# Performance work log

Hardware: AMD Instinct MI355X
Metric: run time of the kernel (lower is better)

Reference implementation:

```python
"""Hybrid chunk-causal streaming-encoder layer with Hymba-style parallel head groups.

One layer = pre-RMSNorm -> single combined input projection whose columns are
partitioned between a GLA head group (gated linear attention, chunked scan) and an
MLA head group (multi-head latent attention with low-rank KV and a decoupled rotary
key, QK-norm, block-causal chunk mask) -> concatenation of both groups' head outputs
-> single output projection -> residual; then pre-RMSNorm -> squared-ReLU MLP -> residual.

Inputs:  x (BATCH, SEQ, D_MODEL) float32, positions (BATCH, SEQ) int32 (absolute stream
         positions used by the rotary key/query part), plus per-layer parameters.
Output:  (BATCH, SEQ, D_MODEL).
"""
import jax
import jax.numpy as jnp
from jax import lax

D_MODEL = 1024
BATCH = 2
SEQ = 8192
DEPTH = 1

CHUNK = 64
QBLOCK = 128
EPS = 1e-6

GLA_HEADS = 4
GLA_DK = 64
GLA_DV = 128
GLA_GATE_RANK = 16
GLA_GATE_NORMALIZER = 16.0
GLA_LOG_GATE_MIN = -1.0

MLA_HEADS = 8
MLA_Q_RANK = 256
MLA_KV_RANK = 128
MLA_NOPE = 64
MLA_ROPE = 32
MLA_V = 64
ROPE_BASE = 10000.0

GLA_QK_W = GLA_HEADS * GLA_DK
GLA_V_W = GLA_HEADS * GLA_DV
D_PROJ = 2 * GLA_QK_W + 2 * GLA_V_W + GLA_GATE_RANK + MLA_Q_RANK + MLA_KV_RANK + MLA_ROPE
D_MIX = GLA_V_W + MLA_HEADS * MLA_V

D_FF = 4 * D_MODEL


def _rmsnorm(x, g):
    xf = x.astype(jnp.float32)
    y = xf * lax.rsqrt(jnp.mean(xf * xf, axis=-1, keepdims=True) + EPS)
    return (y * g.astype(jnp.float32)).astype(x.dtype)


def _proj_split_points():
    widths = (GLA_QK_W, GLA_QK_W, GLA_V_W, GLA_GATE_RANK, GLA_V_W, MLA_Q_RANK, MLA_KV_RANK)
    pts, acc = [], 0
    for w in widths:
        acc += w
        pts.append(acc)
    return pts


def _gla_chunked(q, k, v, log_a):
    """Gated linear attention S_t = diag(a_t) S_{t-1} + k_t^T v_t, o_t = q_t S_t,
    computed chunkwise (chunk = CHUNK). q, k, log_a: (B,S,H,DK); v: (B,S,H,DV)."""
    b_, s_, h_, dk = q.shape
    dv = v.shape[-1]
    n = s_ // CHUNK

    def to_chunks(t):
        return t.astype(jnp.float32).reshape(b_, n, CHUNK, h_, t.shape[-1]).transpose(0, 3, 1, 2, 4)

    q, k, v, log_a = to_chunks(q), to_chunks(k), to_chunks(v), to_chunks(log_a)
    cum = jnp.cumsum(log_a, axis=3)
    q_dec = q * (dk ** -0.5) * jnp.exp(cum)
    k_inv = k * jnp.exp(-cum)
    causal = jnp.tril(jnp.ones((CHUNK, CHUNK), dtype=bool))
    scores = jnp.where(causal, jnp.einsum('bhncd,bhnjd->bhncj', q_dec, k_inv), 0.0)
    o_intra = jnp.einsum('bhncj,bhnjv->bhncv', scores, v)

    cum_last = cum[:, :, :, -1, :]
    k_to_end = k * jnp.exp(cum_last[:, :, :, None, :] - cum)
    chunk_kv = jnp.einsum('bhncd,bhncv->bhndv', k_to_end, v)

    def step(state, inp):
        decay, kv = inp
        return jnp.exp(decay)[..., None] * state + kv, state

    init = jnp.zeros((b_, h_, dk, dv), jnp.float32)
    _, prev = lax.scan(step, init, (jnp.moveaxis(cum_last, 2, 0), jnp.moveaxis(chunk_kv, 2, 0)))
    prev = jnp.moveaxis(prev, 0, 2)
    o = o_intra + jnp.einsum('bhncd,bhndv->bhncv', q_dec, prev)
    return o.transpose(0, 2, 3, 1, 4).reshape(b_, s_, h_, dv)


def _rope_tables(positions):
    inv_freq = ROPE_BASE ** (-jnp.arange(0, MLA_ROPE, 2, dtype=jnp.float32) / MLA_ROPE)
    ang = positions.astype(jnp.float32)[..., None] * inv_freq
    return jnp.cos(ang)[:, :, None, :], jnp.sin(ang)[:, :, None, :]


def _apply_rope(x, cos, sin):
    half = MLA_ROPE // 2
    xf = x.astype(jnp.float32)
    x1, x2 = xf[..., :half], xf[..., half:]
    return jnp.concatenate([x1 * cos - x2 * sin, x1 * sin + x2 * cos], axis=-1).astype(x.dtype)


def _chunk_causal_attention(q, k, v):
    """Softmax attention with block-causal chunk mask, swept over QBLOCK-query blocks.
    q, k: (B,S,H,DQK); v: (B,S,H,DV) -> (B,S,H*DV)."""
    b_, s_, h_, dqk = q.shape
    dv = v.shape[-1]
    nb = s_ // QBLOCK
    scale = dqk ** -0.5
    qb = q.reshape(b_, nb, QBLOCK, h_, dqk).transpose(1, 0, 3, 2, 4)
    kh = k.transpose(0, 2, 1, 3)
    vh = v.transpose(0, 2, 1, 3)
    key_chunk = jnp.arange(s_) // CHUNK

    def one_block(args):
        q_blk, blk = args
        s = jnp.einsum('bhqd,bhkd->bhqk', q_blk, kh, preferred_element_type=jnp.float32) * scale
        q_chunk = (blk * QBLOCK + jnp.arange(QBLOCK)) // CHUNK
        mask = key_chunk[None, :] <= q_chunk[:, None]
        p = jax.nn.softmax(jnp.where(mask, s, -1e30), axis=-1)
        return jnp.einsum('bhqk,bhkv->bhqv', p.astype(vh.dtype), vh)

    out = lax.map(one_block, (qb, jnp.arange(nb)))
    return out.transpose(1, 0, 3, 2, 4).reshape(b_, s_, h_ * dv)


def setup_inputs(seed: int = 0) -> dict:
    key = jax.random.key(seed)
    ks = jax.random.split(key, 20)
    f32 = jnp.float32

    def w(k, shape, fan_in):
        return jax.random.normal(k, shape, f32) * fan_in ** -0.5

    def gain(k, shape):
        return 1.0 + 0.05 * jax.random.normal(k, shape, f32)

    x = jax.random.normal(ks[0], (BATCH, SEQ, D_MODEL), f32)
    offset = jax.random.randint(ks[1], (BATCH, 1), 0, 64, dtype=jnp.int32) * CHUNK
    positions = (offset + jnp.arange(SEQ, dtype=jnp.int32)[None, :]).astype(jnp.int32)
    return {
        'x': x,
        'positions': positions,
        'attn_norm': gain(ks[2], (DEPTH, D_MODEL)),
        'w_in': w(ks[3], (DEPTH, D_MODEL, D_PROJ), D_MODEL),
        'w_gate_up': w(ks[4], (DEPTH, GLA_GATE_RANK, GLA_QK_W), GLA_GATE_RANK),
        'b_gate': 0.1 * jax.random.normal(ks[5], (DEPTH, GLA_QK_W), f32),
        'gla_out_norm': gain(ks[6], (DEPTH, GLA_DV)),
        'q_a_norm': gain(ks[7], (DEPTH, MLA_Q_RANK)),
        'w_uq': w(ks[8], (DEPTH, MLA_Q_RANK, MLA_HEADS * (MLA_NOPE + MLA_ROPE)), MLA_Q_RANK),
        'kv_a_norm': gain(ks[9], (DEPTH, MLA_KV_RANK)),
        'w_ukv': w(ks[10], (DEPTH, MLA_KV_RANK, MLA_HEADS * (MLA_NOPE + MLA_V)), MLA_KV_RANK),
        'q_head_norm': gain(ks[11], (DEPTH, MLA_NOPE + MLA_ROPE)),
        'k_head_norm': gain(ks[12], (DEPTH, MLA_NOPE + MLA_ROPE)),
        'w_out': w(ks[13], (DEPTH, D_MIX, D_MODEL), D_MIX),
        'mlp_norm': gain(ks[14], (DEPTH, D_MODEL)),
        'w_up': w(ks[15], (DEPTH, D_MODEL, D_FF), D_MODEL),
        'w_down': w(ks[16], (DEPTH, D_FF, D_MODEL), D_FF),
    }


def reference(x, positions, attn_norm, w_in, w_gate_up, b_gate, gla_out_norm, q_a_norm, w_uq,
              kv_a_norm, w_ukv, q_head_norm, k_head_norm, w_out, mlp_norm, w_up, w_down):
    b_, s_, _ = x.shape
    cos, sin = _rope_tables(positions)
    split_pts = _proj_split_points()
    for l in range(DEPTH):
        h = _rmsnorm(x, attn_norm[l])
        z = h @ w_in[l]
        zq, zk, zv, zgate, zg, zcq, zckv, zkpe = jnp.split(z, split_pts, axis=-1)

        gq = zq.reshape(b_, s_, GLA_HEADS, GLA_DK)
        gk = zk.reshape(b_, s_, GLA_HEADS, GLA_DK)
        gv = zv.reshape(b_, s_, GLA_HEADS, GLA_DV)
        gate_logit = (zgate @ w_gate_up[l] + b_gate[l]).astype(jnp.float32)
        log_a = jnp.maximum(jax.nn.log_sigmoid(gate_logit) / GLA_GATE_NORMALIZER, GLA_LOG_GATE_MIN)
        log_a = log_a.reshape(b_, s_, GLA_HEADS, GLA_DK)
        o_gla = _gla_chunked(gq, gk, gv, log_a).astype(x.dtype)
        o_gla = _rmsnorm(o_gla, gla_out_norm[l]) * jax.nn.silu(zg.reshape(b_, s_, GLA_HEADS, GLA_DV))
        o_gla = o_gla.reshape(b_, s_, GLA_V_W)

        q = (_rmsnorm(zcq, q_a_norm[l]) @ w_uq[l]).reshape(b_, s_, MLA_HEADS, MLA_NOPE + MLA_ROPE)
        kv = (_rmsnorm(zckv, kv_a_norm[l]) @ w_ukv[l]).reshape(b_, s_, MLA_HEADS, MLA_NOPE + MLA_V)
        k_nope, v = kv[..., :MLA_NOPE], kv[..., MLA_NOPE:]
        k_pe = jnp.broadcast_to(zkpe[:, :, None, :], (b_, s_, MLA_HEADS, MLA_ROPE))
        k = jnp.concatenate([k_nope, k_pe], axis=-1)
        q = _rmsnorm(q, q_head_norm[l])
        k = _rmsnorm(k, k_head_norm[l])
        q = jnp.concatenate([q[..., :MLA_NOPE], _apply_rope(q[..., MLA_NOPE:], cos, sin)], axis=-1)
        k = jnp.concatenate([k[..., :MLA_NOPE], _apply_rope(k[..., MLA_NOPE:], cos, sin)], axis=-1)
        o_mla = _chunk_causal_attention(q, k, v)

        x = x + jnp.concatenate([o_gla, o_mla], axis=-1) @ w_out[l]

        h = _rmsnorm(x, mlp_norm[l])
        x = x + jnp.square(jax.nn.relu(h @ w_up[l])) @ w_down[l]
    return x
```

## Files before the change

kernel.hip:

```cpp
#include <hip/hip_runtime.h>
#include <cstdio>
#include <cstdint>
#ifndef DUP_MASK
#define DUP_MASK 0u
#endif
#define DUPL(k) (((DUP_MASK) >> (k)) & 1u)

constexpr int BATCH = 2, SEQ = 8192, DM = 1024, M = BATCH * SEQ;
constexpr int DPROJ = 1968, NZ = 2048, DFF = 4096;
constexpr int GH = 4, GDK = 64, GDV = 128, GRANK = 16, NCH = SEQ / 64;
constexpr int MH = 8, QRANK = 256, KVRANK = 128, NOPE = 64, ROPE = 32, MV = 64, DQK = 96;
constexpr float EPS = 1e-6f;
constexpr float QSCALE = 0.10206207261596577f * 1.4426950408889634f;
constexpr int ZC_Q = 0, ZC_K = 256, ZC_V = 512, ZC_G = 1024, ZC_CQ = 1536, ZC_CKV = 1792, ZC_KPE = 1920, ZC_GATE = 1952;
__host__ __device__ __forceinline__ size_t ztile(size_t r, int c) { return ((r >> 4) * 64 + (size_t)(c >> 5)) * 512 + (r & 15) * 32 + (c & 31); }

constexpr size_t MiB = 1u << 20;
constexpr size_t WS_CTL = 0;
constexpr size_t WS_WIN = 1 * MiB, WS_WUQ = 5 * MiB, WS_WUKV = 6 * MiB, WS_WO = 7 * MiB, WS_WUP = 9 * MiB, WS_WDN = 17 * MiB;
constexpr size_t WS_SSQ = 25 * MiB, WS_DEC = 512 * 1024, WS_COS = 26 * MiB, WS_SIN = 27 * MiB;
constexpr size_t CTL_ZERO_BYTES = 64 * 1024;
constexpr size_t WS_SSQQ = 5 * MiB + 512 * 1024, WS_SSQKV = 5 * MiB + 768 * 1024, WS_SSQPE = 6 * MiB + 512 * 1024;
constexpr size_t WS_A = 28 * MiB;
constexpr size_t WS_B = 60 * MiB;
// ... 25 lines not shown
    const float* q_a_norm; const float* w_uq; const float* kv_a_norm; const float* w_ukv; const float* q_head_norm; const float* k_head_norm;
    const float* w_out; const float* mlp_norm; const float* w_up; const float* w_down;
    float* out; unsigned char* ws;
};
constexpr int NT = 512;

__device__ __forceinline__ int win_src_col(int n) {
    if (n < 1024) return n;
    if (n < 1536) return n - 1024 + 1040;
    if (n < 1792) return n - 1536 + 1552;
    if (n < 1920) return n - 1792 + 1808;
    if (n < 1952) return n - 1920 + 1936;
    if (n < 1968) return n - 1952 + 1024;
    return -1;
}
struct MapWin { __device__ __forceinline__ int operator()(int n) const { return win_src_col(n); } };
struct MapUq  { __device__ __forceinline__ int operator()(int n) const { const int h = n >> 7, j = n & 127; return j < DQK ? h * DQK + j : -1; } };
struct MapId  { __device__ __forceinline__ int operator()(int n) const { return n; } };
template <bool GAIN, class CMap>
__device__ __forceinline__ void p0_transpose_item(const float* W, int K, int Nsrc, int N, bf16* WT, const float* kgain, float* scr, int item, int lane, const CMap& cmap) {
    const int nblk = N / 32, kb = item / nblk, nb = item % nblk, k0 = 64 * kb, n0 = 32 * nb;
    const int sc = cmap(n0 + (lane & 31)); const float keep = sc >= 0 ? 1.f : 0.f; const int scc = sc >= 0 ? sc : 0;
    const float* wp = W + (size_t)(k0 + (lane >> 5)) * Nsrc + scc;
    float v[32];
#pragma unroll
    for (int i = 0; i < 32; ++i) v[i] = wp[(size_t)(2 * i) * Nsrc];
#pragma unroll
    for (int i = 0; i < 32; ++i) { const int kk = 2 * i + (lane >> 5); float t = v[i] * keep; if (GAIN) t *= kgain[k0 + kk]; scr[kk * 33 + (lane & 31)] = t; }
    asm volatile("s_waitcnt lgkmcnt(0)" ::: "memory");
    const int c = lane & 7;
#pragma unroll
    for (int j = 0; j < 4; ++j) { const int n = (lane >> 3) + 8 * j; const float* s = scr + (8 * c) * 33 + n;
        u32x4 o; o.x = pk2(s[0 * 33], s[1 * 33]); o.y = pk2(s[2 * 33], s[3 * 33]); o.z = pk2(s[4 * 33], s[5 * 33]); o.w = pk2(s[6 * 33], s[7 * 33]);
        *(u32x4*)(WT + ((size_t)((n0 + n) >> 4) * (K >> 5) + ((k0 + 8 * c) >> 5)) * 512 + ((n0 + n) & 15) * 32 + ((k0 + 8 * c) & 31)) = o; }
    asm volatile("s_waitcnt lgkmcnt(0)" ::: "memory");
}
__device__ __forceinline__ void p0_prologue(const Ctx& C, float* lds) {
    const size_t gt = (size_t)blockIdx.x * NT + otid(), GT = (size_t)gridDim.x * NT;
    bf16* win = (bf16*)(C.ws + WS_WIN); bf16* wuq = (bf16*)(C.ws + WS_WUQ); bf16* wukv = (bf16*)(C.ws + WS_WUKV);
    bf16* wo = (bf16*)(C.ws + WS_WO); bf16* wup = (bf16*)(C.ws + WS_WUP); bf16* wdn = (bf16*)(C.ws + WS_WDN);
    {   const int lane_ = otid() & 63, wv = otid() >> 6; float* scr = lds + wv * (64 * 33 + 32);
        const int gw_ = (int)(gt >> 6), NGW_ = (int)(GT >> 6);
        constexpr int I_IN = (DM / 64) * (NZ / 32), I_UQ = (QRANK / 64) * (1024 / 32), I_UKV = (KVRANK / 64) * (1024 / 32), I_O = (DM / 64) * (DM / 32), I_UP = (DM / 64) * (DFF / 32), I_DN = (DFF / 64) * (DM / 32);
        constexpr int NITEMS = I_IN + I_UQ + I_UKV;
        (void)wo; (void)wup; (void)wdn; (void)I_O; (void)I_UP; (void)I_DN;
        for (int it = gw_; it < NITEMS; it += NGW_) {
            int r = it;
            if (r < I_IN) { p0_transpose_item<false>(C.w_in, DM, DPROJ, NZ, win, nullptr, scr, r, lane_, MapWin{}); continue; } r -= I_IN;
            if (r < I_UQ) { p0_transpose_item<true>(C.w_uq, QRANK, MH * DQK, 1024, wuq, C.q_a_norm, scr, r, lane_, MapUq{}); continue; } r -= I_UQ;
            p0_transpose_item<true>(C.w_ukv, KVRANK, 1024, 1024, wukv, C.kv_a_norm, scr, r, lane_, MapId{});
        }
    }
    const int lane = otid() & 63; const int gw = (int)(gt >> 6), NGW = (int)(GT >> 6);
    bf16* XN = (bf16*)(C.ws + WS_A); float* COS = (float*)(C.ws + WS_COS); float* SIN = (float*)(C.ws + WS_SIN);
    f32x4 gn[4];
#pragma unroll
    for (int j = 0; j < 4; ++j) gn[j] = ((const f32x4*)C.attn_norm)[lane + 64 * j];
    for (int m = gw; m < M; m += 2 * NGW) {
        const int m2 = m + NGW;
        const f32x4* xa = (const f32x4*)(C.x + (size_t)m * DM) + lane; const f32x4* xb = (const f32x4*)(C.x + (size_t)(m2 < M ? m2 : m) * DM) + lane;
        f32x4 va[4], vb[4]; float sa = 0.f, sb = 0.f;
#pragma unroll
        for (int j = 0; j < 4; ++j) { va[j] = xa[64 * j]; vb[j] = xb[64 * j]; }
#pragma unroll
        for (int j = 0; j < 4; ++j) { sa += (va[j].x * va[j].x + va[j].y * va[j].y) + (va[j].z * va[j].z + va[j].w * va[j].w); sb += (vb[j].x * vb[j].x + vb[j].y * vb[j].y) + (vb[j].z * vb[j].z + vb[j].w * vb[j].w); }
        const float ra = rsqrtf(wave_sum(sa) * (1.f / DM) + EPS), rb = rsqrtf(wave_sum(sb) * (1.f / DM) + EPS);
        u32x2* oa = (u32x2*)(XN + (size_t)m * DM) + lane; u32x2* ob = (u32x2*)(XN + (size_t)m2 * DM) + lane;
#pragma unroll
        for (int j = 0; j < 4; ++j) { u32x2 w; w.x = pk2(va[j].x * ra * gn[j].x, va[j].y * ra * gn[j].y); w.y = pk2(va[j].z * ra * gn[j].z, va[j].w * ra * gn[j].w); oa[64 * j] = w; }
        if (m2 < M) {
#pragma unroll
            for (int j = 0; j < 4; ++j) { u32x2 w; w.x = pk2(vb[j].x * rb * gn[j].x, vb[j].y * rb * gn[j].y); w.y = pk2(vb[j].z * rb * gn[j].z, vb[j].w * rb * gn[j].w); ob[64 * j] = w; } }
    }
    for (size_t i = gt; i < (size_t)M * 16; i += GT) { const int m = (int)(i >> 4), f = (int)(i & 15);
        const float invf = exp2f(-(float)(2 * f) * (1.f / 32.f) * 13.287712379549449f);
        const float ang = (float)C.pos[m] * invf; float sn, cs; sincosf(ang, &sn, &cs); COS[i] = cs; SIN[i] = sn; }
}

__device__ __forceinline__ void p0_late_weights(const Ctx& C, float* lds) {
    const unsigned t = otid(); if (t < 256) return;
    bf16* wo = (bf16*)(C.ws + WS_WO); bf16* wup = (bf16*)(C.ws + WS_WUP); bf16* wdn = (bf16*)(C.ws + WS_WDN);
    const int lane_ = t & 63, wv = (t >> 6) - 4; float* scr = lds + wv * (64 * 33 + 32);
    const int gw_ = (int)blockIdx.x * 4 + wv, NGW_ = (int)gridDim.x * 4;
    constexpr int I_O = (DM / 64) * (DM / 32), I_UP = (DM / 64) * (DFF / 32), I_DN = (DFF / 64) * (DM / 32);
    for (int it = gw_; it < I_O + I_UP + I_DN; it += NGW_) {
        int r = it;
        if (r < I_UP) { p0_transpose_item<true>(C.w_up, DM, DFF, DFF, wup, C.mlp_norm, scr, r, lane_, MapId{}); continue; } r -= I_UP;
        if (r < I_DN) { p0_transpose_item<false>(C.w_down, DFF, DM, DM, wdn, nullptr, scr, r, lane_, MapId{}); continue; } r -= I_DN;
        p0_transpose_item<false>(C.w_out, DM, DM, DM, wo, nullptr, scr, r, lane_, MapId{});
    }
}

__device__ __forceinline__ void unpack8(const u32x4 w, float (&v)[8]) { v[0] = bf2f(w.x & 0xffffu); v[1] = bf2f(w.x >> 16); v[2] = bf2f(w.y & 0xffffu); v[3] = bf2f(w.y >> 16);
    v[4] = bf2f(w.z & 0xffffu); v[5] = bf2f(w.z >> 16); v[6] = bf2f(w.w & 0xffffu); v[7] = bf2f(w.w >> 16); }
__device__ __forceinline__ u32x4 pack8(const float (&v)[8]) { u32x4 w; w.x = pk2(v[0], v[1]); w.y = pk2(v[2], v[3]); w.z = pk2(v[4], v[5]); w.w = pk2(v[6], v[7]); return w; }
constexpr float LOG2E = 1.4426950408889634f, LN2 = 0.6931471805599453f;
__device__ __forceinline__ float fexp(float x) { return __builtin_amdgcn_exp2f(x * LOG2E); }
__device__ __forceinline__ float log_gate(float gl) { const float ls = fminf(gl, 0.f) - LN2 * __builtin_amdgcn_logf(1.f + fexp(-fabsf(gl))); return fmaxf(ls * (1.f / 16.f), -1.f); }
__device__ __forceinline__ float silu_f(float g) { return g * __builtin_amdgcn_rcpf(1.f + fexp(-g)); }
__device__ __forceinline__ void gla_scan(const Ctx& C) {
    const float* CKV = (const float*)(C.ws + WS_CKV); const float* DEC = (const float*)(C.ws + WS_DEC); bf16* PREV = (bf16*)(C.ws + WS_A);
    if (otid() >= 256) return;
    for (int e = blockIdx.x * 256 + otid(); e < BATCH * GH * 128 * 64; e += gridDim.x * 256) {
        const int d = e & 63, v = (e >> 6) & 127, bh = e >> 13; float st = 0.f;
        for (int n0 = 0; n0 < NCH; n0 += 16) {
            float cv[16], dv[16];
#pragma unroll
            for (int i = 0; i < 16; ++i) { const size_t u = (size_t)bh * NCH + n0 + i; cv[i] = CKV[(u * 128 + v) * 64 + d]; dv[i] = DEC[u * 64 + d]; }
#pragma unroll
            for (int i = 0; i < 16; ++i) { const size_t u = (size_t)bh * NCH + n0 + i; PREV[(u * 128 + v) * 64 + d] = (bf16)f2bf(st); st = dv[i] * st + cv[i]; }
        }
    }
}

namespace att {
typedef short bf16x8 __attribute__((ext_vector_type(8)));
typedef short s16x4 __attribute__((ext_vector_type(4)));
typedef float f32x16 __attribute__((ext_vector_type(16)));
typedef __attribute__((address_space(3))) const char* lds_cptr;
constexpr int KSLOT = 12288, VSLOT = 8192, LDS_K = 0, LDS_V = 3 * KSLOT, LDS_WS = LDS_V + 3 * VSLOT, LDS_OST = LDS_WS + 8 * 256, LDS_TOTAL = LDS_OST + 8 * 4096;
constexpr int QP = MH * DQK, VP = MH * MV;
#define ATT_SBAR() __builtin_amdgcn_sched_barrier(0)
__device__ __forceinline__ int crow(int r, int hi) { return (r & 3) + 8 * (r >> 2) + 4 * hi; }
__device__ __forceinline__ void glds16(const void* gsrc, unsigned lds_dst) { unsigned keep;
    asm volatile("s_mov_b32 %0, m0\n\ts_mov_b32 m0, %2\n\ts_nop 0\n\tglobal_load_lds_dwordx4 %1, off\n\ts_mov_b32 m0, %0" : "=&s"(keep) : "v"(gsrc), "s"(lds_dst) : "memory"); }
typedef float f32x2_t __attribute__((ext_vector_type(2))); typedef __bf16 bf16x2_t __attribute__((ext_vector_type(2)));
__device__ __forceinline__ unsigned cvtpk_s(float lo, float hi) { f32x2_t v = {lo, hi}; bf16x2_t b = __builtin_convertvector(v, bf16x2_t); return __builtin_bit_cast(unsigned, b); }
typedef short att_v4i16 __attribute__((ext_vector_type(4)));
__device__ __forceinline__ s16x4 vtr(lds_cptr p) { return __builtin_bit_cast(s16x4, __builtin_amdgcn_ds_read_tr16_b64_v4i16((__attribute__((address_space(3))) att_v4i16*)p)); }
#define ATT_MX3(a, b, c) __builtin_fmaxf(__builtin_fmaxf((a), (b)), (c))
__device__ __forceinline__ float rowmax(const f32x16& p0, const f32x16& p1) {
    float a = ATT_MX3(p0[0], p0[1], p1[0]), b = ATT_MX3(p0[2], p0[3], p1[1]); a = ATT_MX3(a, p1[2], p1[3]);
#pragma unroll
    for (int r = 4; r < 16; r += 4) { a = ATT_MX3(a, p0[r], p0[r + 1]); b = ATT_MX3(b, p0[r + 2], p0[r + 3]); a = ATT_MX3(a, p1[r], p1[r + 1]); b = ATT_MX3(b, p1[r + 2], p1[r + 3]); }
    float m = __builtin_fmaxf(a, b); auto rr = __builtin_amdgcn_permlane32_swap(__float_as_uint(m), __float_as_uint(m), false, false);
    return __builtin_fmaxf(__uint_as_float(rr[0]), __uint_as_float(rr[1])); }
__device__ __forceinline__ void pv(f32x16* o, int vb, bf16x8 pa0, bf16x8 pa1, bf16x8 pa2, bf16x8 pa3) {
#pragma unroll
    for (int d0 = 0; d0 < 2; ++d0) { s16x4 lo[4], hi[4];
#pragma unroll
        for (int ks = 0; ks < 4; ++ks) {
            asm volatile("ds_read_b64_tr_b16 %0,%1 offset:%c2" : "=&v"(lo[ks]) : "v"(vb), "i"(d0 * 4096 + ks * 1024) : "memory");
            asm volatile("ds_read_b64_tr_b16 %0,%1 offset:%c2" : "=&v"(hi[ks]) : "v"(vb), "i"(d0 * 4096 + ks * 1024 + 512) : "memory"); }
        asm volatile("s_waitcnt lgkmcnt(0)" ::: "memory"); ATT_SBAR();
#define ATT_PK(k) (bf16x8){lo[k][0], lo[k][1], lo[k][2], lo[k][3], hi[k][0], hi[k][1], hi[k][2], hi[k][3]}
        o[d0] = __builtin_amdgcn_mfma_f32_32x32x16_bf16(pa0, ATT_PK(0), o[d0], 0, 0, 0);
        o[d0] = __builtin_amdgcn_mfma_f32_32x32x16_bf16(pa1, ATT_PK(1), o[d0], 0, 0, 0);
        o[d0] = __builtin_amdgcn_mfma_f32_32x32x16_bf16(pa2, ATT_PK(2), o[d0], 0, 0, 0);
        o[d0] = __builtin_amdgcn_mfma_f32_32x32x16_bf16(pa3, ATT_PK(3), o[d0], 0, 0, 0);
#undef ATT_PK
    }
}
#define ATT_WAIT_BAR0() asm volatile("s_waitcnt vmcnt(0) lgkmcnt(0)\n\ts_barrier" ::: "memory")
template <int THRL>
__device__ __forceinline__ void attn_unit(int b, int h, int qb, const bf16* Q, const bf16* K, const bf16* V, bf16* O, char* shm) {
    const int tid = threadIdx.x, lane = tid & 63, r32 = lane & 31, hi = lane >> 5; const int wid = __builtin_amdgcn_readfirstlane(tid >> 6);
    const long rowbase = (long)b * SEQ; const int q0 = qb * 256; const int NTL = 4 * qb + 4, tmax = 4 * qb + (wid >> 1);
    const bf16* Qw = Q + (rowbase + q0 + wid * 32) * QP + h * DQK;
    const long bh = (long)b * MH + h;
    const bf16* ksrc0 = K + (bh * 128 * 12 + wid) * 512 + lane * 8;
    const bf16* ksrc1 = K + (bh * 128 * 12 + 8 + (wid & 3)) * 512 + lane * 8;
    const bf16* vsrc = V + (bh * 128 * 2 + (wid >> 2)) * 2048 + (16 * (wid & 3) + (lane >> 2)) * 32 + (lane & 3) * 8;
    const unsigned lds0 = (unsigned)(uintptr_t)shm;
    const unsigned kdst0 = lds0 + LDS_K + wid * 1024, kdst1 = lds0 + LDS_K + (8 + (wid & 3)) * 1024, vdst = lds0 + LDS_V + wid * 1024;
    float* wsf = (float*)(shm + LDS_WS) + wid * 64;
#define ATT_DMA(t, s) do { glds16(ksrc0 + (long)(t) * 6144, (unsigned)__builtin_amdgcn_readfirstlane(kdst0 + (s) * KSLOT)); \
        if (wid < 4) glds16(ksrc1 + (long)(t) * 6144, (unsigned)__builtin_amdgcn_readfirstlane(kdst1 + (s) * KSLOT)); \
        glds16(vsrc + (long)(t) * 4096, (unsigned)__builtin_amdgcn_readfirstlane(vdst + (s) * VSLOT)); } while (0)
    ATT_DMA(0, 0);
    bf16x8 qr[6];
#pragma unroll
    for (int d0 = 0; d0 < 6; ++d0) qr[d0] = *reinterpret_cast<const bf16x8*>(&Qw[(long)r32 * QP + d0 * 16 + hi * 8]);
    float mhat = 0.f, l_reg = 0.f; f32x16 o[2]; o[0] = f32x16{}; o[1] = f32x16{}; f32x16 negm = f32x16{}; asm volatile("" : "+v"(negm));
    const lds_cptr shm3 = (lds_cptr)shm;
    const int vlane = ((lane >> 4) & 1) * 32 + (lane & 3) * 8 + (4 * hi + ((lane & 15) >> 2)) * 64;
    u32x4 pw0 = (u32x4){0u, 0u, 0u, 0u}, pw1 = pw0, pw2 = pw0, pw3 = pw0;
    s16x4 vlo[8], vhi[8];
#define ATT_KRD(slot, d0) do { ka[slot] = *(const __attribute__((address_space(3))) bf16x8*)(kp + (d0) * 2048); kb[slot] = *(const __attribute__((address_space(3))) bf16x8*)(kp + (d0) * 2048 + 512); } while (0)
#define ATT_VRD(i) do { vlo[i] = vtr(vp + (((i) >> 2) * 4096 + ((i) & 3) * 1024)); vhi[i] = vtr(vp + (((i) >> 2) * 4096 + ((i) & 3) * 1024 + 512)); } while (0)
#define ATT_QKSM(t, s) do { \
        const lds_cptr kp = shm3 + LDS_K + (s) * KSLOT + hi * 1024 + r32 * 16; const lds_cptr vp = shm3 + LDS_V + (s) * VSLOT + vlane; \
        f32x16 p0, p1; bf16x8 ka[3], kb[3]; \
        ATT_KRD(0, 0); ATT_KRD(1, 1); ATT_SBAR(); \
        ATT_KRD(2, 2); p0 = __builtin_amdgcn_mfma_f32_32x32x16_bf16(ka[0], qr[0], negm, 0, 0, 0); p1 = __builtin_amdgcn_mfma_f32_32x32x16_bf16(kb[0], qr[0], negm, 0, 0, 0); ATT_VRD(0); ATT_VRD(1); ATT_SBAR(); \
        ATT_KRD(0, 3); p0 = __builtin_amdgcn_mfma_f32_32x32x16_bf16(ka[1], qr[1], p0, 0, 0, 0); p1 = __builtin_amdgcn_mfma_f32_32x32x16_bf16(kb[1], qr[1], p1, 0, 0, 0); ATT_VRD(2); ATT_VRD(3); ATT_SBAR(); \
        ATT_KRD(1, 4); p0 = __builtin_amdgcn_mfma_f32_32x32x16_bf16(ka[2], qr[2], p0, 0, 0, 0); p1 = __builtin_amdgcn_mfma_f32_32x32x16_bf16(kb[2], qr[2], p1, 0, 0, 0); ATT_VRD(4); ATT_VRD(5); ATT_SBAR(); \
        ATT_KRD(2, 5); p0 = __builtin_amdgcn_mfma_f32_32x32x16_bf16(ka[0], qr[3], p0, 0, 0, 0); p1 = __builtin_amdgcn_mfma_f32_32x32x16_bf16(kb[0], qr[3], p1, 0, 0, 0); ATT_VRD(6); ATT_VRD(7); ATT_SBAR(); \
        p0 = __builtin_amdgcn_mfma_f32_32x32x16_bf16(ka[1], qr[4], p0, 0, 0, 0); p1 = __builtin_amdgcn_mfma_f32_32x32x16_bf16(kb[1], qr[4], p1, 0, 0, 0); ATT_SBAR(); \
        p0 = __builtin_amdgcn_mfma_f32_32x32x16_bf16(ka[2], qr[5], p0, 0, 0, 0); p1 = __builtin_amdgcn_mfma_f32_32x32x16_bf16(kb[2], qr[5], p1, 0, 0, 0); ATT_SBAR(); \
        const float rm = rowmax(p0, p1); \
        if ((t) == 0) { mhat = rm; \
            _Pragma("unroll") for (int r = 0; r < 16; ++r) { p0[r] -= rm; p1[r] -= rm; } \
            _Pragma("unroll") for (int r = 0; r < 16; ++r) negm[r] = -mhat; \
            asm volatile("" : "+v"(negm)); \
        } else if (__any(rm > (float)THRL)) { const float dl = __builtin_fmaxf(rm, 0.f); mhat += dl; \
            _Pragma("unroll") for (int r = 0; r < 16; ++r) { p0[r] -= dl; p1[r] -= dl; } \
            _Pragma("unroll") for (int r = 0; r < 16; ++r) negm[r] = -mhat; \
            asm volatile("" : "+v"(negm)); \
            const float f = __builtin_amdgcn_exp2f(-dl); l_reg *= f; if (hi == 0) wsf[r32] = f; \
            asm volatile("s_waitcnt lgkmcnt(0)" ::: "memory"); \
            _Pragma("unroll") for (int d_ = 0; d_ < 2; ++d_) _Pragma("unroll") for (int r = 0; r < 16; ++r) o[d_][r] *= wsf[crow(r, hi)]; } \
        float sa0, sa1, sa2, sa3;        \
        p0[0] = __builtin_amdgcn_exp2f(p0[0]); p1[0] = __builtin_amdgcn_exp2f(p1[0]); p0[1] = __builtin_amdgcn_exp2f(p0[1]); p1[1] = __builtin_amdgcn_exp2f(p1[1]); \
        _Pragma("unroll") for (int r = 2; r < 16; r += 2) { p0[r] = __builtin_amdgcn_exp2f(p0[r]); p1[r] = __builtin_amdgcn_exp2f(p1[r]); p0[r + 1] = __builtin_amdgcn_exp2f(p0[r + 1]); p1[r + 1] = __builtin_amdgcn_exp2f(p1[r + 1]); \
            if (r == 2) { asm("v_add_f32 %0, %1, %2" : "=v"(sa0) : "v"(p0[0]), "v"(p0[2])); asm("v_add_f32 %0, %1, %2" : "=v"(sa1) : "v"(p1[0]), "v"(p1[2])); asm("v_add_f32 %0, %1, %2" : "=v"(sa2) : "v"(p0[1]), "v"(p0[3])); asm("v_add_f32 %0, %1, %2" : "=v"(sa3) : "v"(p1[1]), "v"(p1[3])); } \
            else { asm("v_add_f32 %0, %0, %1" : "+v"(sa0) : "v"(p0[r])); asm("v_add_f32 %0, %0, %1" : "+v"(sa1) : "v"(p1[r])); asm("v_add_f32 %0, %0, %1" : "+v"(sa2) : "v"(p0[r + 1])); asm("v_add_f32 %0, %0, %1" : "+v"(sa3) : "v"(p1[r + 1])); } } \
        l_reg += (sa0 + sa1) + (sa2 + sa3); \
        pw0 = (u32x4){cvtpk_s(p0[0], p0[1]), cvtpk_s(p0[2], p0[3]), cvtpk_s(p0[4], p0[5]), cvtpk_s(p0[6], p0[7])}; \
        pw1 = (u32x4){cvtpk_s(p0[8], p0[9]), cvtpk_s(p0[10], p0[11]), cvtpk_s(p0[12], p0[13]), cvtpk_s(p0[14], p0[15])}; \
        pw2 = (u32x4){cvtpk_s(p1[0], p1[1]), cvtpk_s(p1[2], p1[3]), cvtpk_s(p1[4], p1[5]), cvtpk_s(p1[6], p1[7])}; \
        pw3 = (u32x4){cvtpk_s(p1[8], p1[9]), cvtpk_s(p1[10], p1[11]), cvtpk_s(p1[12], p1[13]), cvtpk_s(p1[14], p1[15])}; \
    } while (0)
#define ATT_VFR(i) (bf16x8){vlo[i][0], vlo[i][1], vlo[i][2], vlo[i][3], vhi[i][0], vhi[i][1], vhi[i][2], vhi[i][3]}
#define ATT_PV(s) do { ATT_SBAR(); \
        o[0] = __builtin_amdgcn_mfma_f32_32x32x16_bf16(__builtin_bit_cast(bf16x8, pw0), ATT_VFR(0), o[0], 0, 0, 0); o[1] = __builtin_amdgcn_mfma_f32_32x32x16_bf16(__builtin_bit_cast(bf16x8, pw0), ATT_VFR(4), o[1], 0, 0, 0); \
        o[0] = __builtin_amdgcn_mfma_f32_32x32x16_bf16(__builtin_bit_cast(bf16x8, pw1), ATT_VFR(1), o[0], 0, 0, 0); o[1] = __builtin_amdgcn_mfma_f32_32x32x16_bf16(__builtin_bit_cast(bf16x8, pw1), ATT_VFR(5), o[1], 0, 0, 0); \
        o[0] = __builtin_amdgcn_mfma_f32_32x32x16_bf16(__builtin_bit_cast(bf16x8, pw2), ATT_VFR(2), o[0], 0, 0, 0); o[1] = __builtin_amdgcn_mfma_f32_32x32x16_bf16(__builtin_bit_cast(bf16x8, pw2), ATT_VFR(6), o[1], 0, 0, 0); \
        o[0] = __builtin_amdgcn_mfma_f32_32x32x16_bf16(__builtin_bit_cast(bf16x8, pw3), ATT_VFR(3), o[0], 0, 0, 0); o[1] = __builtin_amdgcn_mfma_f32_32x32x16_bf16(__builtin_bit_cast(bf16x8, pw3), ATT_VFR(7), o[1], 0, 0, 0); \
    } while (0)
    int s_cur = 0, s_prev = 2;
    if (wid < 4) __builtin_amdgcn_s_setprio(1);
    if (wid < 4) {
        for (int t = 0; t < NTL; ++t) {
            ATT_WAIT_BAR0();
            const int s_next = (s_cur == 2) ? 0 : s_cur + 1;
            if (t + 1 < NTL) ATT_DMA(t + 1, s_next);
            if (t <= tmax) { ATT_QKSM(t, s_cur); ATT_PV(s_cur); }
            s_prev = s_cur; s_cur = s_next;
        }
    } else {
        for (int t = 0; t < NTL; ++t) {
            ATT_WAIT_BAR0();
            const int s_next = (s_cur == 2) ? 0 : s_cur + 1;
            if (t + 1 < NTL) ATT_DMA(t + 1, s_next);
            if (t >= 1 && t - 1 <= tmax) ATT_PV(s_prev);
            if (t <= tmax) ATT_QKSM(t, s_cur);
            s_prev = s_cur; s_cur = s_next;
        }
        if (NTL - 1 <= tmax) ATT_PV(s_prev);
    }
    __builtin_amdgcn_s_setprio(0);
    { auto rr = __builtin_amdgcn_permlane32_swap(__float_as_uint(l_reg), __float_as_uint(l_reg), false, false); l_reg = __uint_as_float(rr[0]) + __uint_as_float(rr[1]); }
    if (hi == 0) wsf[32 + r32] = l_reg;
    asm volatile("s_waitcnt lgkmcnt(0)" ::: "memory");
    float rli[16];
#pragma unroll
    for (int r = 0; r < 16; ++r) rli[r] = __builtin_amdgcn_rcpf(wsf[32 + crow(r, hi)]);
    const long orow0 = rowbase + q0 + wid * 32; const int ocol0 = 512 + h * MV;
    { bf16* stg = (bf16*)(shm + LDS_OST) + wid * 2048;
#pragma unroll
        for (int r = 0; r < 16; ++r) { const int orow = crow(r, hi);
#pragma unroll
            for (int d0 = 0; d0 < 2; ++d0) stg[orow * 64 + d0 * 32 + r32] = (bf16)f2bf(o[d0][r] * rli[r]); }
        asm volatile("s_waitcnt lgkmcnt(0)" ::: "memory");
#pragma unroll
        for (int i = 0; i < 4; ++i) { const int row = i * 8 + (lane >> 3), ch = lane & 7; const u32x4 v = *(const u32x4*)(stg + row * 64 + ch * 8); const long r = orow0 + row; const int c = ocol0 + ch * 8;
            *(u32x4*)(O + ((r >> 4) * 32 + (c >> 5)) * 512 + (r & 15) * 32 + (c & 31)) = v; } }
    asm volatile("s_waitcnt lgkmcnt(0)\n\ts_barrier" ::: "memory");
#undef ATT_DMA
#undef ATT_QKSM
#undef ATT_KRD
#undef ATT_VRD
#undef ATT_VFR
#undef ATT_PV
}
__device__ __forceinline__ void attn_phase(const Ctx& C, char* lds) {
    const bf16* QF = (const bf16*)(C.ws + WS_QF); const bf16* KF = (const bf16*)(C.ws + WS_KF); const bf16* VF = (const bf16*)(C.ws + WS_VF); bf16* O = (bf16*)(C.ws + WS_B);
    const int G = (int)gridDim.x, bx = (int)blockIdx.x; const int vcu = (G % 8 == 0) ? (bx % 8) * (G / 8) + bx / 8 : bx;
    for (int i = vcu; i < BATCH * MH * 32; i += G) { const int bh = (i & 255) >> 4, s = i & 15, qb = (i < 256) ? 31 - s : s;
        attn_unit<8>(bh >> 3, bh & 7, qb, QF, KF, VF, O, lds); }
    __syncthreads();
}
}

namespace gla {
using att::bf16x8; using att::s16x4; using att::f32x16; using att::lds_cptr; using att::crow; using att::cvtpk_s;
constexpr int L_VIMG = 0, L_QIMG = 16384, L_KIMG = 24576, L_WT = 32768, L_OBUF = 36864, OLD = 132, L_WG = 73728, L_BG = L_WG + 16384;
#define GLA_BAR() asm volatile("s_waitcnt lgkmcnt(0)\n\ts_barrier" ::: "memory")
__device__ __forceinline__ void stage_gate(const Ctx& C, unsigned char* lds) {
    const int tid = threadIdx.x;
#pragma unroll
    for (int i = 0; i < 2; ++i) *(f32x4*)(lds + L_WG + (tid + NT * i) * 16) = *(const f32x4*)(C.w_gate_up + (tid + NT * i) * 4);
    if (tid < 64) *(f32x4*)(lds + L_BG + tid * 16) = *(const f32x4*)(C.b_gate + tid * 4);
}
__device__ __forceinline__ void cum_rows(const u32x4 g0, const u32x4 g1, int h, const unsigned char* lds, float (&cum)[8], float (&tot)[8]) {
    const int tid = threadIdx.x, lane = tid & 63; const int wv = __builtin_amdgcn_readfirstlane(tid >> 6);
    float zg[16];
    { float a[8], b[8]; unpack8(g0, a); unpack8(g1, b);
#pragma unroll
      for (int j = 0; j < 8; ++j) { zg[j] = a[j]; zg[8 + j] = b[j]; } }
    float x[8];
    { const f32x4 b0 = *(const f32x4*)(lds + L_BG + (h * 64 + 8 * wv) * 4), b1 = *(const f32x4*)(lds + L_BG + (h * 64 + 8 * wv + 4) * 4);
      x[0] = b0.x; x[1] = b0.y; x[2] = b0.z; x[3] = b0.w; x[4] = b1.x; x[5] = b1.y; x[6] = b1.z; x[7] = b1.w; }
#pragma unroll
    for (int gh = 0; gh < 2; ++gh) { f32x4 w0[8], w1[8];
#pragma unroll
        for (int g = 0; g < 8; ++g) { w0[g] = *(const f32x4*)(lds + L_WG + ((gh * 8 + g) * 256 + h * 64 + 8 * wv) * 4); w1[g] = *(const f32x4*)(lds + L_WG + ((gh * 8 + g) * 256 + h * 64 + 8 * wv + 4) * 4); }
#pragma unroll
        for (int g = 0; g < 8; ++g) { const float z = zg[gh * 8 + g];
            x[0] += z * w0[g].x; x[1] += z * w0[g].y; x[2] += z * w0[g].z; x[3] += z * w0[g].w; x[4] += z * w1[g].x; x[5] += z * w1[g].y; x[6] += z * w1[g].z; x[7] += z * w1[g].w; } }
#pragma unroll
    for (int j = 0; j < 8; ++j) x[j] = log_gate(x[j]);
#define GLA_DPP(v, ctrl, rmask) __builtin_bit_cast(float, __builtin_amdgcn_update_dpp(0, __builtin_bit_cast(int, (v)), (ctrl), (rmask), 0xF, true))
#pragma unroll
    for (int j = 0; j < 8; ++j) { float v = x[j];
        v += GLA_DPP(v, 0x111, 0xF); v += GLA_DPP(v, 0x112, 0xF); v += GLA_DPP(v, 0x114, 0xF); v += GLA_DPP(v, 0x118, 0xF);
        v += GLA_DPP(v, 0x142, 0xA); v += GLA_DPP(v, 0x143, 0xC);
        cum[j] = v; tot[j] = __builtin_bit_cast(float, __builtin_amdgcn_readlane(__builtin_bit_cast(int, v), 63)); }
#undef GLA_DPP
}
__device__ __forceinline__ void trfrag4(int base, bf16x8 (&f)[4]) {
    s16x4 lo[4], hi[4];
#pragma unroll
    for (int ks = 0; ks < 4; ++ks) {
        asm volatile("ds_read_b64_tr_b16 %0,%1 offset:%c2" : "=&v"(lo[ks]) : "v"(base), "i"(ks * 1024) : "memory");
        asm volatile("ds_read_b64_tr_b16 %0,%1 offset:%c2" : "=&v"(hi[ks]) : "v"(base), "i"(ks * 1024 + 512) : "memory"); }
    asm volatile("s_waitcnt lgkmcnt(0)" ::: "memory"); __builtin_amdgcn_sched_barrier(0);
#pragma unroll
    for (int ks = 0; ks < 4; ++ks) f[ks] = (bf16x8){lo[ks][0], lo[ks][1], lo[ks][2], lo[ks][3], hi[ks][0], hi[ks][1], hi[ks][2], hi[ks][3]};
}
struct Raw { u32x4 q, k, v0, v1, g0, g1, z0, z1; bf16x8 pf[4]; };
template <bool P2>
__device__ __forceinline__ void load_raw(const Ctx& C, int u, Raw& R) {
    const bf16* Z = (const bf16*)(C.ws + WS_Z); const bf16* PREV = (const bf16*)(C.ws + WS_A);
    const int tid = threadIdx.x, lane = tid & 63, r32 = lane & 31, hi = lane >> 5, c = tid >> 3, dc = tid & 7; const int wv = __builtin_amdgcn_readfirstlane(tid >> 6);
    const int n = u % NCH, h = (u / NCH) % GH, b = u / (NCH * GH); const int row0 = b * SEQ + n * 64;
    const size_t rl_ = (size_t)(row0 + lane);
    R.k = *(const u32x4*)(Z + ztile(rl_, ZC_K + h * 64 + 8 * wv)); R.g0 = *(const u32x4*)(Z + ztile(rl_, ZC_GATE)); R.g1 = *(const u32x4*)(Z + ztile(rl_, ZC_GATE + 8));
    { const int j = tid >> 4, cc = tid & 15; R.v0 = *(const u32x4*)(Z + ztile((size_t)(row0 + j), ZC_V + h * 128 + cc * 8)); R.v1 = *(const u32x4*)(Z + ztile((size_t)(row0 + 32 + j), ZC_V + h * 128 + cc * 8)); }
    if (P2) { R.q = *(const u32x4*)(Z + ztile(rl_, ZC_Q + h * 64 + 8 * wv)); const size_t rc_ = (size_t)(row0 + c); R.z0 = *(const u32x4*)(Z + ztile(rc_, ZC_G + h * 128 + 16 * dc)); R.z1 = *(const u32x4*)(Z + ztile(rc_, ZC_G + h * 128 + 16 * dc + 8));
        const int cb = wv & 3;
#pragma unroll
        for (int s = 0; s < 4; ++s) R.pf[s] = *(const bf16x8*)(PREV + ((size_t)u * 128 + 32 * cb + r32) * 64 + 16 * s + 8 * hi); }
}
__device__ __forceinline__ void store_vimg(const Raw& R, unsigned char* lds) {
    const int tid = threadIdx.x, j = tid >> 4, cc = tid & 15;
    *(u32x4*)(lds + L_VIMG + (cc >> 2) * 4096 + j * 64 + (cc & 3) * 16) = R.v0; *(u32x4*)(lds + L_VIMG + (cc >> 2) * 4096 + (32 + j) * 64 + (cc & 3) * 16) = R.v1;
}
__device__ __forceinline__ void pass1(const Ctx& C, unsigned char* lds) {
    float* CKV = (float*)(C.ws + WS_CKV); float* DEC = (float*)(C.ws + WS_DEC);
    const int tid = threadIdx.x, lane = tid & 63, r32 = lane & 31, hi = lane >> 5, c = tid >> 3, dc = tid & 7; const int wv = __builtin_amdgcn_readfirstlane(tid >> 6);
    const unsigned lds0 = (unsigned)(uintptr_t)lds; const int lpart = ((lane >> 4) & 1) * 32 + (lane & 3) * 8 + (4 * hi + ((lane & 15) >> 2)) * 64;
    const int NU = BATCH * GH * NCH, G = (int)gridDim.x;
    __syncthreads(); stage_gate(C, lds);
    Raw cur; if ((int)blockIdx.x < NU) load_raw<false>(C, (int)blockIdx.x, cur);
    for (int u = blockIdx.x; u < NU; u += G) {
        const int h = (u / NCH) % GH;
        Raw nxt = cur; if (u + G < NU) load_raw<false>(C, u + G, nxt);
        GLA_BAR();
        store_vimg(cur, lds);
        float kv[8]; unpack8(cur.k, kv);
        float cum[8], tot[8]; cum_rows(cur.g0, cur.g1, h, lds, cum, tot);
#pragma unroll
        for (int j = 0; j < 8; ++j) kv[j] *= fexp(tot[j] - cum[j]);
        *(u32x4*)(lds + L_QIMG + (wv >> 2) * 4096 + lane * 64 + (wv & 3) * 16) = pack8(kv);
        if (lane == 63) {
#pragma unroll
            for (int j = 0; j < 8; ++j) DEC[(size_t)u * 64 + 8 * wv + j] = fexp(tot[j]); }
        GLA_BAR();
        const int vb = wv >> 1, db = wv & 1;
        bf16x8 af[4], bfr[4]; trfrag4((int)(lds0 + L_VIMG + vb * 4096) + lpart, af); trfrag4((int)(lds0 + L_QIMG + db * 4096) + lpart, bfr);
        f32x16 o = f32x16{};
#pragma unroll
        for (int ks = 0; ks < 4; ++ks) o = __builtin_amdgcn_mfma_f32_32x32x16_bf16(af[ks], bfr[ks], o, 0, 0, 0);
#pragma unroll
        for (int r = 0; r < 16; ++r) CKV[((size_t)u * 128 + 32 * vb + crow(r, hi)) * 64 + 32 * db + r32] = o[r];
        cur = nxt;
    }
    __syncthreads();
}
__device__ __forceinline__ void pass2(const Ctx& C, unsigned char* lds) {
    bf16* MIX = (bf16*)(C.ws + WS_B);
    const int tid = threadIdx.x, lane = tid & 63, r32 = lane & 31, hi = lane >> 5, c = tid >> 3, dc = tid & 7; const int wv = __builtin_amdgcn_readfirstlane(tid >> 6);
    const unsigned lds0 = (unsigned)(uintptr_t)lds; const int lpart = ((lane >> 4) & 1) * 32 + (lane & 3) * 8 + (4 * hi + ((lane & 15) >> 2)) * 64;
    const lds_cptr L3 = (lds_cptr)lds; float* obuf = (float*)(lds + L_OBUF);
    const int rb = wv >> 2, cb = wv & 3;
    const int NU = BATCH * GH * NCH, G = (int)gridDim.x;
    f32x4 gn[4];
#pragma unroll
    for (int i = 0; i < 4; ++i) gn[i] = *(const f32x4*)(C.gla_out_norm + 16 * dc + 4 * i);
    __syncthreads(); stage_gate(C, lds);
    Raw cur; if ((int)blockIdx.x < NU) load_raw<true>(C, (int)blockIdx.x, cur);
    for (int u = blockIdx.x; u < NU; u += G) {
        const int n = u % NCH, h = (u / NCH) % GH, b = u / (NCH * GH); const int row0 = b * SEQ + n * 64;
        Raw nxt = cur; if (u + G < NU) load_raw<true>(C, u + G, nxt);
        GLA_BAR();
        store_vimg(cur, lds);
        float qv[8], kv[8]; unpack8(cur.q, qv); unpack8(cur.k, kv);
        float cum[8], tot[8]; cum_rows(cur.g0, cur.g1, h, lds, cum, tot);
#pragma unroll
        for (int j = 0; j < 8; ++j) { qv[j] *= 0.125f * fexp(cum[j]); kv[j] *= fexp(-cum[j]); }
        *(u32x4*)(lds + L_QIMG + wv * 1024 + lane * 16) = pack8(qv); *(u32x4*)(lds + L_KIMG + wv * 1024 + lane * 16) = pack8(kv);
        GLA_BAR();
        bf16x8 qr[4];
#pragma unroll
        for (int s = 0; s < 4; ++s) qr[s] = *(const __attribute__((address_space(3))) bf16x8*)(L3 + L_QIMG + (2 * s + hi) * 1024 + (32 * rb + r32) * 16);
        f32x16 p0 = f32x16{}, p1 = f32x16{};
#pragma unroll
        for (int s = 0; s < 4; ++s) { const lds_cptr kp = L3 + L_KIMG + (2 * s + hi) * 1024 + r32 * 16;
            const bf16x8 a0 = *(const __attribute__((address_space(3))) bf16x8*)(kp), a1 = *(const __attribute__((address_space(3))) bf16x8*)(kp + 512);
            p0 = __builtin_amdgcn_mfma_f32_32x32x16_bf16(a0, qr[s], p0, 0, 0, 0); p1 = __builtin_amdgcn_mfma_f32_32x32x16_bf16(a1, qr[s], p1, 0, 0, 0); }
        const int cq = 32 * rb + r32;
#pragma unroll
        for (int r = 0; r < 16; ++r) { const int j = crow(r, hi); p0[r] = (j <= cq) ? p0[r] : 0.f; p1[r] = (j + 32 <= cq) ? p1[r] : 0.f; }
        u32x4 pw0, pw1, pw2, pw3;
        pw0 = (u32x4){cvtpk_s(p0[0], p0[1]), cvtpk_s(p0[2], p0[3]), cvtpk_s(p0[4], p0[5]), cvtpk_s(p0[6], p0[7])};
        pw1 = (u32x4){cvtpk_s(p0[8], p0[9]), cvtpk_s(p0[10], p0[11]), cvtpk_s(p0[12], p0[13]), cvtpk_s(p0[14], p0[15])};
        pw2 = (u32x4){cvtpk_s(p1[0], p1[1]), cvtpk_s(p1[2], p1[3]), cvtpk_s(p1[4], p1[5]), cvtpk_s(p1[6], p1[7])};
        pw3 = (u32x4){cvtpk_s(p1[8], p1[9]), cvtpk_s(p1[10], p1[11]), cvtpk_s(p1[12], p1[13]), cvtpk_s(p1[14], p1[15])};
        __builtin_amdgcn_sched_barrier(0);
        bf16x8 vf[4]; trfrag4((int)(lds0 + L_VIMG + cb * 4096) + lpart, vf);
        f32x16 o = f32x16{};
        o = __builtin_amdgcn_mfma_f32_32x32x16_bf16(__builtin_bit_cast(bf16x8, pw0), vf[0], o, 0, 0, 0);
        o = __builtin_amdgcn_mfma_f32_32x32x16_bf16(__builtin_bit_cast(bf16x8, pw1), vf[1], o, 0, 0, 0);
        o = __builtin_amdgcn_mfma_f32_32x32x16_bf16(__builtin_bit_cast(bf16x8, pw2), vf[2], o, 0, 0, 0);
        o = __builtin_amdgcn_mfma_f32_32x32x16_bf16(__builtin_bit_cast(bf16x8, pw3), vf[3], o, 0, 0, 0);
#pragma unroll
        for (int s = 0; s < 4; ++s) o = __builtin_amdgcn_mfma_f32_32x32x16_bf16(qr[s], cur.pf[s], o, 0, 0, 0);
#pragma unroll
        for (int r = 0; r < 16; ++r) obuf[(32 * rb + crow(r, hi)) * OLD + 32 * cb + r32] = o[r];
        GLA_BAR();
        { float ov[16];
#pragma unroll
// ... 575 lines not shown
```

Before: 639.8 us.

## Skip online softmax max via QK-norm score bound and pipeline QK against softmax

Because of QK-norm, attention scores have a provable upper bound from the q/k head-norm gains. The code computes that bound at runtime, and when it is small enough it uses a template variant that skips the per-tile row-max reduction and rescaling, exponentiating raw scores directly. The first wave group's loop is also restructured so softmax+PV of the previous tile is interleaved with QK of the current tile, as the other group already does. This adds register pressure from keeping p0/p1 live across iterations, and correctness relies on the bound plus its rounding margin holding in bf16.

```diff
diff --git a/kernel.hip b/kernel.hip
--- a/kernel.hip
+++ b/kernel.hip
@@ -201,7 +201,7 @@
     }
 }
 #define ATT_WAIT_BAR0() asm volatile("s_waitcnt vmcnt(0) lgkmcnt(0)\n\ts_barrier" ::: "memory")
-template <int THRL>
+template <int THRL, bool NOMAX>
 __device__ __forceinline__ void attn_unit(int b, int h, int qb, const bf16* Q, const bf16* K, const bf16* V, bf16* O, char* shm) {
     const int tid = threadIdx.x, lane = tid & 63, r32 = lane & 31, hi = lane >> 5; const int wid = __builtin_amdgcn_readfirstlane(tid >> 6);
     const long rowbase = (long)b * SEQ; const int q0 = qb * 256; const int NTL = 4 * qb + 4, tmax = 4 * qb + (wid >> 1);
@@ -220,16 +220,17 @@
     bf16x8 qr[6];
 #pragma unroll
     for (int d0 = 0; d0 < 6; ++d0) qr[d0] = *reinterpret_cast<const bf16x8*>(&Qw[(long)r32 * QP + d0 * 16 + hi * 8]);
-    float mhat = 0.f, l_reg = 0.f; f32x16 o[2]; o[0] = f32x16{}; o[1] = f32x16{}; f32x16 negm = f32x16{}; asm volatile("" : "+v"(negm));
+    asm volatile("" :: "v"(qr[0]), "v"(qr[1]), "v"(qr[2]), "v"(qr[3]), "v"(qr[4]), "v"(qr[5]));
+    float mhat = 0.f, l_reg = 0.f; f32x16 o[2]; o[0] = f32x16{}; o[1] = f32x16{}; f32x16 negm = f32x16{}; if constexpr (!NOMAX) asm volatile("" : "+v"(negm));
     const lds_cptr shm3 = (lds_cptr)shm;
     const int vlane = ((lane >> 4) & 1) * 32 + (lane & 3) * 8 + (4 * hi + ((lane & 15) >> 2)) * 64;
     u32x4 pw0 = (u32x4){0u, 0u, 0u, 0u}, pw1 = pw0, pw2 = pw0, pw3 = pw0;
-    s16x4 vlo[8], vhi[8];
+    s16x4 vlo[8], vhi[8]; f32x16 p0 = f32x16{}, p1 = f32x16{};
 #define ATT_KRD(slot, d0) do { ka[slot] = *(const __attribute__((address_space(3))) bf16x8*)(kp + (d0) * 2048); kb[slot] = *(const __attribute__((address_space(3))) bf16x8*)(kp + (d0) * 2048 + 512); } while (0)
 #define ATT_VRD(i) do { vlo[i] = vtr(vp + (((i) >> 2) * 4096 + ((i) & 3) * 1024)); vhi[i] = vtr(vp + (((i) >> 2) * 4096 + ((i) & 3) * 1024 + 512)); } while (0)
-#define ATT_QKSM(t, s) do { \
+#define ATT_QK(s) do { \
         const lds_cptr kp = shm3 + LDS_K + (s) * KSLOT + hi * 1024 + r32 * 16; const lds_cptr vp = shm3 + LDS_V + (s) * VSLOT + vlane; \
-        f32x16 p0, p1; bf16x8 ka[3], kb[3]; \
+        bf16x8 ka[3], kb[3]; \
         ATT_KRD(0, 0); ATT_KRD(1, 1); ATT_SBAR(); \
         ATT_KRD(2, 2); p0 = __builtin_amdgcn_mfma_f32_32x32x16_bf16(ka[0], qr[0], negm, 0, 0, 0); p1 = __builtin_amdgcn_mfma_f32_32x32x16_bf16(kb[0], qr[0], negm, 0, 0, 0); ATT_VRD(0); ATT_VRD(1); ATT_SBAR(); \
         ATT_KRD(0, 3); p0 = __builtin_amdgcn_mfma_f32_32x32x16_bf16(ka[1], qr[1], p0, 0, 0, 0); p1 = __builtin_amdgcn_mfma_f32_32x32x16_bf16(kb[1], qr[1], p1, 0, 0, 0); ATT_VRD(2); ATT_VRD(3); ATT_SBAR(); \
@@ -237,7 +238,9 @@
         ATT_KRD(2, 5); p0 = __builtin_amdgcn_mfma_f32_32x32x16_bf16(ka[0], qr[3], p0, 0, 0, 0); p1 = __builtin_amdgcn_mfma_f32_32x32x16_bf16(kb[0], qr[3], p1, 0, 0, 0); ATT_VRD(6); ATT_VRD(7); ATT_SBAR(); \
         p0 = __builtin_amdgcn_mfma_f32_32x32x16_bf16(ka[1], qr[4], p0, 0, 0, 0); p1 = __builtin_amdgcn_mfma_f32_32x32x16_bf16(kb[1], qr[4], p1, 0, 0, 0); ATT_SBAR(); \
         p0 = __builtin_amdgcn_mfma_f32_32x32x16_bf16(ka[2], qr[5], p0, 0, 0, 0); p1 = __builtin_amdgcn_mfma_f32_32x32x16_bf16(kb[2], qr[5], p1, 0, 0, 0); ATT_SBAR(); \
-        const float rm = rowmax(p0, p1); \
+    } while (0)
+#define ATT_SM(t) do { \
+        if constexpr (!NOMAX) { const float rm = rowmax(p0, p1); \
         if ((t) == 0) { mhat = rm; \
             _Pragma("unroll") for (int r = 0; r < 16; ++r) { p0[r] -= rm; p1[r] -= rm; } \
             _Pragma("unroll") for (int r = 0; r < 16; ++r) negm[r] = -mhat; \
@@ -248,7 +251,7 @@
             asm volatile("" : "+v"(negm)); \
             const float f = __builtin_amdgcn_exp2f(-dl); l_reg *= f; if (hi == 0) wsf[r32] = f; \
             asm volatile("s_waitcnt lgkmcnt(0)" ::: "memory"); \
-            _Pragma("unroll") for (int d_ = 0; d_ < 2; ++d_) _Pragma("unroll") for (int r = 0; r < 16; ++r) o[d_][r] *= wsf[crow(r, hi)]; } \
+            _Pragma("unroll") for (int d_ = 0; d_ < 2; ++d_) _Pragma("unroll") for (int r = 0; r < 16; ++r) o[d_][r] *= wsf[crow(r, hi)]; } } \
         float sa0, sa1, sa2, sa3;        \
         p0[0] = __builtin_amdgcn_exp2f(p0[0]); p1[0] = __builtin_amdgcn_exp2f(p1[0]); p0[1] = __builtin_amdgcn_exp2f(p0[1]); p1[1] = __builtin_amdgcn_exp2f(p1[1]); \
         _Pragma("unroll") for (int r = 2; r < 16; r += 2) { p0[r] = __builtin_amdgcn_exp2f(p0[r]); p1[r] = __builtin_amdgcn_exp2f(p1[r]); p0[r + 1] = __builtin_amdgcn_exp2f(p0[r + 1]); p1[r + 1] = __builtin_amdgcn_exp2f(p1[r + 1]); \
@@ -274,16 +277,20 @@
             ATT_WAIT_BAR0();
             const int s_next = (s_cur == 2) ? 0 : s_cur + 1;
             if (t + 1 < NTL) ATT_DMA(t + 1, s_next);
-            if (t <= tmax) { ATT_QKSM(t, s_cur); ATT_PV(s_cur); }
+            if (t >= 1 && t - 1 <= tmax) { ATT_SM(t - 1); ATT_PV(s_prev); }
+            if (t <= tmax) ATT_QK(s_cur);
+            asm volatile("" : "+v"(o[0]), "+v"(o[1]), "+v"(p0), "+v"(p1));
             s_prev = s_cur; s_cur = s_next;
         }
+        if (NTL - 1 <= tmax) { ATT_SM(NTL - 1); ATT_PV(s_prev); }
     } else {
         for (int t = 0; t < NTL; ++t) {
             ATT_WAIT_BAR0();
             const int s_next = (s_cur == 2) ? 0 : s_cur + 1;
             if (t + 1 < NTL) ATT_DMA(t + 1, s_next);
             if (t >= 1 && t - 1 <= tmax) ATT_PV(s_prev);
-            if (t <= tmax) ATT_QKSM(t, s_cur);
+            if (t <= tmax) { ATT_QK(s_cur); ATT_SM(t); }
+            asm volatile("" : "+v"(o[0]), "+v"(o[1]));
             s_prev = s_cur; s_cur = s_next;
         }
         if (NTL - 1 <= tmax) ATT_PV(s_prev);
@@ -307,7 +314,8 @@
             *(u32x4*)(O + ((r >> 4) * 32 + (c >> 5)) * 512 + (r & 15) * 32 + (c & 31)) = v; } }
     asm volatile("s_waitcnt lgkmcnt(0)\n\ts_barrier" ::: "memory");
 #undef ATT_DMA
-#undef ATT_QKSM
+#undef ATT_QK
+#undef ATT_SM
 #undef ATT_KRD
 #undef ATT_VRD
 #undef ATT_VFR
@@ -316,8 +324,14 @@
 __device__ __forceinline__ void attn_phase(const Ctx& C, char* lds) {
     const bf16* QF = (const bf16*)(C.ws + WS_QF); const bf16* KF = (const bf16*)(C.ws + WS_KF); const bf16* VF = (const bf16*)(C.ws + WS_VF); bf16* O = (bf16*)(C.ws + WS_B);
     const int G = (int)gridDim.x, bx = (int)blockIdx.x; const int vcu = (G % 8 == 0) ? (bx % 8) * (G / 8) + bx / 8 : bx;
+    float gq = 0.f, gk = 0.f;
+    for (int i = (int)(threadIdx.x & 63); i < DQK; i += 64) { gq = __builtin_fmaxf(gq, __builtin_fabsf(C.q_head_norm[i])); gk = __builtin_fmaxf(gk, __builtin_fabsf(C.k_head_norm[i])); }
+#pragma unroll
+    for (int o = 32; o >= 1; o >>= 1) { gq = __builtin_fmaxf(gq, __shfl_xor(gq, o)); gk = __builtin_fmaxf(gk, __shfl_xor(gk, o)); }
+    const float sbound = 9.7980f * 1.4427f * 1.02f * gq * gk;
+    const bool nomax = __builtin_amdgcn_readfirstlane((int)(sbound < 64.f)) != 0;
     for (int i = vcu; i < BATCH * MH * 32; i += G) { const int bh = (i & 255) >> 4, s = i & 15, qb = (i < 256) ? 31 - s : s;
-        attn_unit<8>(bh >> 3, bh & 7, qb, QF, KF, VF, O, lds); }
+        if (nomax) attn_unit<8, true>(bh >> 3, bh & 7, qb, QF, KF, VF, O, lds); else attn_unit<8, false>(bh >> 3, bh & 7, qb, QF, KF, VF, O, lds); }
     __syncthreads();
 }
 }
```

Measured after the change: 635.2 us. No clear change (-0.7%).
